# Performance work log

Measured on AMD Instinct MI355X. Metric: run time of the kernel, lower is better.

Reference implementation:

```python
"""Hybrid decoder trunk: 4 interleaved layers (sliding-window GQA with attention sinks / forgetting attention),
each followed by a dense SwiGLU FFN, with Gemma-2 style sandwich RMSNorm around every sub-layer.

Inputs:
  x          (BATCH, SEQ, D_MODEL) float32  residual stream
  positions  (BATCH, SEQ) int32             token positions (partial rotary in the sliding-window layers)
  norm_gains (DEPTH, 4, D_MODEL)            [pre-mixer, post-mixer, pre-ffn, post-ffn] RMSNorm gains
  swa_w_in   (N_SWA, D_MODEL, (N_HEADS + 2*SWA_KV_HEADS)*HEAD_DIM)  combined q/k/v projection
  swa_sinks  (N_SWA, N_HEADS)               learned per-head sink logits
  swa_w_out  (N_SWA, N_HEADS*HEAD_DIM, D_MODEL)
  fox_w_in   (N_FOX, D_MODEL, 3*N_HEADS*HEAD_DIM + N_HEADS)  combined q/k/v/forget-gate projection
  fox_b_f    (N_FOX, N_HEADS)               forget-gate biases
  fox_w_out  (N_FOX, N_HEADS*HEAD_DIM, D_MODEL)
  ffn_w_gate_up (DEPTH, D_MODEL, 2*D_FF), ffn_w_down (DEPTH, D_FF, D_MODEL)
Output: (BATCH, SEQ, D_MODEL)
"""
import math
import jax, jax.numpy as jnp
from jax import lax

D_MODEL = 2048
BATCH = 2
SEQ = 8192
DEPTH = 4

N_MIXERS = 2
HEAD_DIM = 64
N_HEADS = D_MODEL // HEAD_DIM
SWA_KV_HEADS = 8
SWA_GROUP = N_HEADS // SWA_KV_HEADS
WINDOW = 128
BLOCK = 128
ROPE_THETA = 500000.0
ROT_DIM = HEAD_DIM // 4
D_FF = int(math.ceil((8 * D_MODEL / 3) / 256) * 256)
N_SWA = (DEPTH + 1) // 2
N_FOX = DEPTH // 2
RMS_EPS = 1e-6


def rmsnorm(x, g):
    x32 = x.astype(jnp.float32)
    y = x32 * lax.rsqrt(jnp.mean(x32 * x32, axis=-1, keepdims=True) + RMS_EPS) * g.astype(jnp.float32)
    return y.astype(x.dtype)


def rotary_tables(positions, dtype):
    inv_freq = ROPE_THETA ** (-jnp.arange(0, ROT_DIM, 2, dtype=jnp.float32) / ROT_DIM)
    ang = positions.astype(jnp.float32)[..., None] * inv_freq
    return jnp.cos(ang)[:, :, None, :].astype(dtype), jnp.sin(ang)[:, :, None, :].astype(dtype)


def partial_rotary(x, cos, sin):
    xr, xp = x[..., :ROT_DIM], x[..., ROT_DIM:]
    x1, x2 = xr[..., :ROT_DIM // 2], xr[..., ROT_DIM // 2:]
    rot = jnp.concatenate([x1 * cos - x2 * sin, x2 * cos + x1 * sin], axis=-1)
    return jnp.concatenate([rot, xp], axis=-1)


def swa_sink_attention(h, w_in, sinks, w_out, cos, sin):
    """Sliding-window GQA with learned per-head sinks, banded 128-query blocks over 256-key bands."""
    B, S, _ = h.shape
    nblk = S // BLOCK
    qkv = h @ w_in
    qd, kd = N_HEADS * HEAD_DIM, SWA_KV_HEADS * HEAD_DIM
    q = qkv[..., :qd].reshape(B, S, N_HEADS, HEAD_DIM)
    k = qkv[..., qd:qd + kd].reshape(B, S, SWA_KV_HEADS, HEAD_DIM)
    v = qkv[..., qd + kd:].reshape(B, S, SWA_KV_HEADS, HEAD_DIM)
    q = partial_rotary(q, cos, sin)
    k = partial_rotary(k, cos, sin)

    qb = q.reshape(B, nblk, BLOCK, SWA_KV_HEADS, SWA_GROUP, HEAD_DIM)

    def band(t):
        tb = t.reshape(B, nblk, BLOCK, SWA_KV_HEADS, HEAD_DIM)
        prev = jnp.pad(tb[:, :-1], ((0, 0), (1, 0), (0, 0), (0, 0), (0, 0)))
        return jnp.concatenate([prev, tb], axis=2)

    kband, vband = band(k), band(v)
    scale = HEAD_DIM ** -0.5
    s = jnp.einsum('bnqkgd,bnskd->bnkgqs', qb, kband).astype(jnp.float32) * scale

    q_loc = jnp.arange(BLOCK)[:, None]
    s_loc = jnp.arange(2 * BLOCK)[None, :]
    rel = BLOCK + q_loc - s_loc
    in_win = (rel >= 0) & (rel < WINDOW)
    has_prev = (jnp.arange(nblk) > 0)[:, None, None] | (s_loc >= BLOCK)[None]
    valid = (in_win[None] & has_prev)[None, :, None, None]
    s = jnp.where(valid, s, -jnp.inf)

    sink = sinks.astype(jnp.float32).reshape(SWA_KV_HEADS, SWA_GROUP)[None, None, :, :, None, None]
    m = jnp.maximum(jnp.max(s, axis=-1, keepdims=True), sink)
    p = jnp.exp(s - m)
    denom = jnp.sum(p, axis=-1, keepdims=True) + jnp.exp(sink - m)
    probs = (p / denom).astype(v.dtype)
    out = jnp.einsum('bnkgqs,bnskd->bnqkgd', probs, vband).reshape(B, S, N_HEADS * HEAD_DIM)
    return out @ w_out


def forgetting_attention(h, w_in, b_f, w_out):
    """FoX: causal softmax attention with logit bias c_t - c_s, c = cumsum(log sigmoid(forget logits))."""
    B, S, _ = h.shape
    nblk = S // BLOCK
    hd = N_HEADS * HEAD_DIM
    proj = h @ w_in
    q = proj[..., :hd].reshape(B, S, N_HEADS, HEAD_DIM)
    k = proj[..., hd:2 * hd].reshape(B, S, N_HEADS, HEAD_DIM)
    v = proj[..., 2 * hd:3 * hd].reshape(B, S, N_HEADS, HEAD_DIM)
    f_logit = proj[..., 3 * hd:]
    log_f = jax.nn.log_sigmoid(f_logit.astype(jnp.float32) + b_f.astype(jnp.float32))
    c = jnp.transpose(jnp.cumsum(log_f, axis=1), (0, 2, 1))
    key_pos = jnp.arange(S)
    scale = HEAD_DIM ** -0.5

    def block(i):
        start = i * BLOCK
        qi = lax.dynamic_slice_in_dim(q, start, BLOCK, axis=1)
        ci = lax.dynamic_slice_in_dim(c, start, BLOCK, axis=2)
        s = jnp.einsum('bqhd,bshd->bhqs', qi, k).astype(jnp.float32) * scale
        s = s + ci[..., :, None] - c[:, :, None, :]
        t_pos = start + jnp.arange(BLOCK)
        s = jnp.where(key_pos[None, :] <= t_pos[:, None], s, -jnp.inf)
        p = jax.nn.softmax(s, axis=-1).astype(v.dtype)
        return jnp.einsum('bhqs,bshd->bqhd', p, v)

    out = lax.map(block, jnp.arange(nblk))
    out = jnp.transpose(out, (1, 0, 2, 3, 4)).reshape(B, S, hd)
    return out @ w_out


def swiglu_ffn(h, w_gate_up, w_down):
    gu = h @ w_gate_up
    gate, up = gu[..., :D_FF], gu[..., D_FF:]
    return (jax.nn.silu(gate) * up) @ w_down


def setup_inputs(seed: int = 0) -> dict:
    key = jax.random.key(seed)
    ks = jax.random.split(key, 10)
    f32 = jnp.float32
    x = jax.random.normal(ks[0], (BATCH, SEQ, D_MODEL), f32)
    positions = jnp.broadcast_to(jnp.arange(SEQ, dtype=jnp.int32), (BATCH, SEQ)).astype(jnp.int32)
    norm_gains = 1.0 + 0.05 * jax.random.normal(ks[1], (DEPTH, 4, D_MODEL), f32)
    swa_in_dim = (N_HEADS + 2 * SWA_KV_HEADS) * HEAD_DIM
    swa_w_in = jax.random.normal(ks[2], (N_SWA, D_MODEL, swa_in_dim), f32) * D_MODEL ** -0.5
    swa_sinks = 0.5 * jax.random.normal(ks[3], (N_SWA, N_HEADS), f32)
    swa_w_out = jax.random.normal(ks[4], (N_SWA, N_HEADS * HEAD_DIM, D_MODEL), f32) * (N_HEADS * HEAD_DIM) ** -0.5
    fox_in_dim = 3 * N_HEADS * HEAD_DIM + N_HEADS
    fox_w_in = jax.random.normal(ks[5], (N_FOX, D_MODEL, fox_in_dim), f32) * D_MODEL ** -0.5
    fox_b_f = 2.0 + 0.5 * jax.random.normal(ks[6], (N_FOX, N_HEADS), f32)
    fox_w_out = jax.random.normal(ks[7], (N_FOX, N_HEADS * HEAD_DIM, D_MODEL), f32) * (N_HEADS * HEAD_DIM) ** -0.5
    ffn_w_gate_up = jax.random.normal(ks[8], (DEPTH, D_MODEL, 2 * D_FF), f32) * D_MODEL ** -0.5
    ffn_w_down = jax.random.normal(ks[9], (DEPTH, D_FF, D_MODEL), f32) * D_FF ** -0.5
    return {"x": x, "positions": positions, "norm_gains": norm_gains,
            "swa_w_in": swa_w_in, "swa_sinks": swa_sinks, "swa_w_out": swa_w_out,
            "fox_w_in": fox_w_in, "fox_b_f": fox_b_f, "fox_w_out": fox_w_out,
            "ffn_w_gate_up": ffn_w_gate_up, "ffn_w_down": ffn_w_down}


def reference(x, positions, norm_gains, swa_w_in, swa_sinks, swa_w_out,
              fox_w_in, fox_b_f, fox_w_out, ffn_w_gate_up, ffn_w_down):
    cos, sin = rotary_tables(positions, x.dtype)
    for i in range(DEPTH):
        g = norm_gains[i]
        h = rmsnorm(x, g[0])
        if i % N_MIXERS == 0:
            j = i // N_MIXERS
            y = swa_sink_attention(h, swa_w_in[j], swa_sinks[j], swa_w_out[j], cos, sin)
        else:
            j = i // N_MIXERS
            y = forgetting_attention(h, fox_w_in[j], fox_b_f[j], fox_w_out[j])
        x = x + rmsnorm(y, g[1])
        h = rmsnorm(x, g[2])
        y = swiglu_ffn(h, ffn_w_gate_up[i], ffn_w_down[i])
        x = x + rmsnorm(y, g[3])
    return x
```

## Files before the change

### kernel.hip

```cpp
#include <hip/hip_runtime.h>
#include <hip/hip_cooperative_groups.h>
#include <cstdio>
#include <cstdint>
#include <cmath>
namespace cg = cooperative_groups;
namespace pg8 {
#define PG8_LAS __attribute__((address_space(3)))
typedef unsigned short bf16_t;
typedef short bf16x8 __attribute__((ext_vector_type(8)));
typedef float f32x4 __attribute__((ext_vector_type(4)));
typedef unsigned u32x4 __attribute__((ext_vector_type(4)));
constexpr int BM = 256, BK = 64, HALF = 128, HTB = HALF * BK * 2  , STAGE_BYTES = 8 * HTB, NXCD = 8, WGM = 8;

__host__ __device__ __forceinline__ int lds_byte(int r, int c) { const int st = (r >> 4) * 2 + (c >> 5), rr = r & 15, cc = c & 31, ob = rr * 64 + cc * 2; return st * 1024 + (ob ^ (((ob >> 9) & 1) << 5)); }
__host__ __device__ __forceinline__ void stage_rc(int b, int& R, int& C) { const int st = b / 1024, sb = b % 1024, swz = sb ^ (((sb >> 9) & 1) << 5); R = (st >> 1) * 16 + swz / 64; C = (st & 1) * 32 + (swz % 64) / 2; }
__host__ __device__ __forceinline__ int perm32(int rho) { const int n = rho >> 4, i = rho & 15; return 8 * (i >> 2) + 4 * n + (i & 3); }

struct Unit { int pm, pn; };
struct Gemm { const bf16_t* A; const bf16_t* Bt; int M, N, K; };

struct StaticOrder {
    int nM, nN, nwg, G, c;
    __host__ __device__ void init(int M, int N, int G_, int c_) { nM = M / BM; nN = N / BM; nwg = nM * nN; G = G_; c = c_; }
    __host__ __device__ bool next(int i, Unit& u) const {
// ... 152 lines not shown
            const bool last = (t == nt - 2);
            const char* a1 = cA + (size_t)(t + 1) * kstep;
            const char* a2 = last ? nA : cA + (size_t)(t + 2) * kstep; const char* b2 = last ? nB : cB + (size_t)(t + 2) * kstep;
            const char* a3 = a2 + kstep; const char* b3 = b2 + kstep;
            if (last && has_next) S.a_ready(nxt);
            if constexpr (SP2) {
            PG8_LDB(B0, 0, 0); PG8_LDB(B1, 0, 1); PG8_SCHED; PG8_LDA(At, 0, 0); PG8_STAGE(PG8_SA(1, 1), a1 + hstep, voffA);
            PG8_WAIT_V(8); PG8_WAIT_L(0); PG8_BAR; PG8_MMA(0, 0, At, B0); PG8_MMA(0, 1, At, B1); PG8_BAR; PG8_SCHED;
            PG8_LDA(At, 0, 1); PG8_STAGE(PG8_SB(0, 0), b2, voffB); PG8_STAGE(PG8_SB(0, 1), b2 + hstep, voffB); PG8_STAGE(PG8_SA(0, 0), a2, voffA);
            PG8_WAIT_V(8); PG8_WAIT_L(0); PG8_BAR; PG8_MMA(1, 0, At, B0); PG8_MMA(1, 1, At, B1); PG8_BAR; PG8_SCHED;
            PG8_LDB(B0, 1, 0); PG8_LDB(B1, 1, 1); PG8_SCHED; PG8_LDA(At, 1, 0); PG8_STAGE(PG8_SA(0, 1), a2 + hstep, voffA);
            PG8_WAIT_V(8); PG8_WAIT_L(0); PG8_BAR; PG8_MMA(0, 0, At, B0); PG8_MMA(0, 1, At, B1); PG8_BAR; PG8_SCHED;
            PG8_LDA(At, 1, 1); PG8_STAGE(PG8_SB(1, 0), b3, voffB); PG8_STAGE(PG8_SB(1, 1), b3 + hstep, voffB); PG8_STAGE(PG8_SA(1, 0), a3, voffA);
            PG8_WAIT_V(8); PG8_WAIT_L(0); PG8_BAR; PG8_MMA(1, 0, At, B0); PG8_MMA(1, 1, At, B1); PG8_BAR; PG8_SCHED;
            } else {
            PG8_LDB(B0, 0, 0); PG8_SCHED; PG8_LDA(At, 0, 0); PG8_STAGE(PG8_SA(1, 1), a1 + hstep, voffA);
            PG8_WAIT_L(8); PG8_BAR; PG8_WAIT_L(0); PG8_MMA(0, 0, At, B0); PG8_BAR; PG8_SCHED;
            PG8_LDB(B1, 0, 1); PG8_STAGE(PG8_SB(0, 0), b2, voffB);
            PG8_BAR; PG8_WAIT_L(0); PG8_MMA(0, 1, At, B1); PG8_BAR;
            PG8_LDA(At, 0, 1); PG8_STAGE(PG8_SA(0, 0), a2, voffA);
            PG8_BAR; PG8_WAIT_L(0); PG8_MMA(1, 0, At, B0); PG8_BAR; PG8_SCHED;
            PG8_STAGE(PG8_SB(0, 1), b2 + hstep, voffB);
            PG8_WAIT_V(6); PG8_BAR; PG8_MMA(1, 1, At, B1); PG8_BAR;
            PG8_LDB(B0, 1, 0); PG8_SCHED; PG8_LDA(At, 1, 0); PG8_STAGE(PG8_SA(0, 1), a2 + hstep, voffA);
            PG8_WAIT_L(8); PG8_BAR; PG8_WAIT_L(0); PG8_MMA(0, 0, At, B0); PG8_BAR; PG8_SCHED;
            PG8_LDB(B1, 1, 1); PG8_STAGE(PG8_SB(1, 0), b3, voffB);
            PG8_BAR; PG8_WAIT_L(0); PG8_MMA(0, 1, At, B1); PG8_BAR;
            PG8_LDA(At, 1, 1); PG8_STAGE(PG8_SA(1, 0), a3, voffA);
            PG8_BAR; PG8_WAIT_L(0); PG8_MMA(1, 0, At, B0); PG8_BAR; PG8_SCHED;
            PG8_STAGE(PG8_SB(1, 1), b3 + hstep, voffB);
            PG8_WAIT_V(6); PG8_BAR; PG8_MMA(1, 1, At, B1); PG8_BAR;
            }
        }
        if constexpr (ALIGN_EPI) { if (wr == 0) PG8_BAR; }
        if constexpr (!Epi::AFTER_DRAIN) { E(acc, cur, wr, wc, fr, fq); S.done(cur); }
        if (!has_next) break;
#pragma unroll
        for (int a = 0; a < 2; ++a)
#pragma unroll
            for (int b = 0; b < 2; ++b)
#pragma unroll
                for (int m = 0; m < 4; ++m)
#pragma unroll
                    for (int n = 0; n < 2; ++n) acc[a][b][m][n] = (f32x4){0.f, 0.f, 0.f, 0.f};
        cur = nxt; cA = nA; cB = nB; ++ui;
        if constexpr (ALIGN_EPI) { if (wr == 1) PG8_BAR; }
    }
    PG8_WAIT_V(0);
    if constexpr (!ALIGN_EPI) { if (wr == 0) PG8_BAR; }
    PG8_BAR;
    if constexpr (Epi::AFTER_DRAIN) { E.fused(acc, cur, wr, wc, fr, fq, lds, wid, lane); S.done(cur); }
#undef PG8_SA
#undef PG8_SB
#undef PG8_STAGE
#undef PG8_LDA
#undef PG8_LDB
#undef PG8_MMA
#undef PG8_WAIT_V
#undef PG8_WAIT_L
#undef PG8_BAR
#undef PG8_SCHED
}
}
#define PG8_ALIGN true
#ifndef PROBE_ST
#define PROBE_ST -1
#define PROBE_LAYER 1
#define PROBE_NSYNC 1
#define PROBE_DUP 0
#define PROBE_PH 8
#define PROBE_FOXREP 1
#define PROBE_FOXVAR 0
#define PROBE_PROREP 1
#define PROBE_SWAREP 1
#endif
#define PG8_SP2 true
constexpr int NWAVES = 8;
constexpr int BATCH = 2, SEQ = 8192, DM = 2048, M = BATCH * SEQ, NH = 32, HD = 64, KVH = 8, DFF = 5632, DEPTH = 4;
constexpr int N_SWA_IN = 3072, N_FOX_IN = 6176, N_FOX_PAD = 6400, N_FOX_MAIN = 6144, N_GU = 2 * DFF;
constexpr float RMS_EPS = 1e-6f, LOG2E = 1.4426950408889634f, C2 = 0.125f * 1.4426950408889634f;
constexpr size_t MiB = 1u << 20; constexpr int RING_BYTES_C = 131072;
constexpr size_t WS_CTL = 0;
constexpr int MISC_OFF = RING_BYTES_C + 320;
constexpr size_t WS_ROPE = 1 * MiB, WS_GATE = 2 * MiB, WS_CUM = 4 * MiB  , WS_KPART = 7 * MiB;
constexpr size_t WS_WSI = 8 * MiB, WS_WSO = 32 * MiB, WS_WFI = 48 * MiB, WS_WFO = 98 * MiB, WS_WGU = 114 * MiB, WS_WDN = 290 * MiB;
constexpr size_t WS_XN = 378 * MiB, WS_QKV = 442 * MiB, WS_HB = WS_QKV, WS_AO = 634 * MiB, WS_Y = 698 * MiB, WS_END = 826 * MiB;
static_assert(WS_WSI + 2ull * N_SWA_IN * DM * 2 <= WS_WSO && WS_WSO + 2ull * DM * DM * 2 <= WS_WFI && WS_WFI + 2ull * N_FOX_PAD * DM * 2 <= WS_WFO && WS_WFO + 2ull * DM * DM * 2 <= WS_WGU
              && WS_WGU + 4ull * N_GU * DM * 2 <= WS_WDN && WS_WDN + 4ull * DM * DFF * 2 <= WS_XN && WS_XN + (size_t)M * DM * 2 <= WS_QKV && WS_QKV + (size_t)M * N_FOX_MAIN * 2 <= WS_AO
              && WS_HB + (size_t)M * DFF * 2 <= WS_AO && WS_AO + (size_t)M * DM * 2 <= WS_Y && WS_Y + (size_t)M * DM * 2 <= WS_END, "d_ws map");
constexpr int RING_BYTES = 131072, LDS_BYTES = 147456;

#define LAS __attribute__((address_space(3)))
typedef unsigned short bf16;
typedef unsigned v4u __attribute__((ext_vector_type(4)));
typedef unsigned v2u __attribute__((ext_vector_type(2)));
typedef float f32x4 __attribute__((ext_vector_type(4)));
typedef float f32x16 __attribute__((ext_vector_type(16)));
typedef short bf16x8 __attribute__((ext_vector_type(8)));
typedef short s16x4 __attribute__((ext_vector_type(4)));
#define LDS_WAIT() asm volatile("s_waitcnt lgkmcnt(0)" ::: "memory")
__device__ __forceinline__ unsigned f2bf(float f) { unsigned u = __builtin_bit_cast(unsigned, f); return (u + 0x7fffu + ((u >> 16) & 1u)) >> 16; }
__device__ __forceinline__ unsigned pk2(float lo, float hi) { return f2bf(lo) | (f2bf(hi) << 16); }
typedef float f32x2_t __attribute__((ext_vector_type(2))); typedef __bf16 bf16x2_t __attribute__((ext_vector_type(2)));
__device__ __forceinline__ unsigned cvtpk(float lo, float hi) { f32x2_t v = {lo, hi}; bf16x2_t b = __builtin_convertvector(v, bf16x2_t); return __builtin_bit_cast(unsigned, b); }
__device__ __forceinline__ float bf2f(unsigned short b) { return __builtin_bit_cast(float, (unsigned)b << 16); }
__device__ __forceinline__ float wave_sum(float v) {
#pragma unroll
    for (int o = 1; o < 64; o <<= 1) v += __shfl_xor(v, o);
    return v;
}

template <int N> __device__ __forceinline__ float row_shl(float v) {
    return __int_as_float(__builtin_amdgcn_update_dpp(0, __float_as_int(v), 0x100 + N, 0xf, 0xf, true));
}
__device__ __forceinline__ int opaque_tid() { int t = threadIdx.x; asm volatile("" : "+v"(t)); return t; }
__device__ __forceinline__ void transpose_item(const float* W, int K, int N, bf16* WT, int k0, int n0, int drow0, LAS float* scr, int lane) {
#pragma unroll 8
    for (int i = 0; i < 32; ++i) { const int kk = 2 * i + (lane >> 5); scr[kk * 33 + (lane & 31)] = __builtin_nontemporal_load(W + (size_t)(k0 + kk) * N + n0 + (lane & 31)); }
    LDS_WAIT(); asm volatile("" ::: "memory");
    const int c = lane & 7;
#pragma unroll
    for (int j = 0; j < 4; ++j) { const int n = (lane >> 3) + 8 * j; const LAS float* s = scr + (8 * c) * 33 + n;
        v4u o; o.x = pk2(s[0 * 33], s[1 * 33]); o.y = pk2(s[2 * 33], s[3 * 33]); o.z = pk2(s[4 * 33], s[5 * 33]); o.w = pk2(s[6 * 33], s[7 * 33]);
        __builtin_nontemporal_store(o, (v4u*)(WT + (size_t)(drow0 + n) * K + k0 + 8 * c)); }
    LDS_WAIT(); asm volatile("" ::: "memory");
}
template <bool GU>
__device__ __forceinline__ void transpose_family(const float* W, int nmat, int K, int N, bf16* WT, size_t dstride, LAS float* scr, int gw, int NGW, int lane) {
    const int nblk = N / 32, per = (K / 64) * nblk, total = nmat * per;
    for (int it = gw; it < total; it += NGW) {
        const int mi = it / per, r = it % per, kb = r / nblk, nb = r % nblk, n0 = nb * 32;
        int drow0 = n0;
        if (GU) { const int j = n0 < DFF ? n0 : n0 - DFF; drow0 = (j >> 7) * 256 + (n0 < DFF ? 0 : 128) + (j & 127); }
        transpose_item(W + (size_t)mi * K * N, K, N, WT + (size_t)mi * dstride, kb * 64, n0, drow0, scr, lane);
    }
}
__device__ __forceinline__ void prenorm_rows(const float* X, const float* g, bf16* XN, int vcu, int NGW) {
    const int tid = opaque_tid(), lane = tid & 63, gw = vcu * NWAVES + __builtin_amdgcn_readfirstlane(tid >> 6);
    for (int m = gw; m < M; m += NGW) {
        const f32x4* xr = (const f32x4*)(X + (size_t)m * DM) + lane;
        f32x4 x[8]; float ss = 0.f;
#pragma unroll
        for (int j = 0; j < 8; ++j) { x[j] = __builtin_nontemporal_load(xr + 64 * j); ss += (x[j].x * x[j].x + x[j].y * x[j].y) + (x[j].z * x[j].z + x[j].w * x[j].w); }
        const float r = 1.0f / sqrtf(wave_sum(ss) * (1.0f / DM) + RMS_EPS);
        v2u* o8 = (v2u*)(XN + (size_t)m * DM) + lane;
#pragma unroll
        for (int j = 0; j < 8; ++j) { const f32x4 gg = ((const f32x4*)g)[lane + 64 * j]; v2u w; w.x = pk2(x[j].x * r * gg.x, x[j].y * r * gg.y); w.y = pk2(x[j].z * r * gg.z, x[j].w * r * gg.w); o8[64 * j] = w; }
    }
}
__device__ __forceinline__ void post_rows(const float* Xsrc, const bf16* Y, const float* g1, const float* g2, float* Xdst, bf16* XN, bool do_next, int vcu, int NGW) {
    const int tid = opaque_tid(), lane = tid & 63, gw = vcu * NWAVES + __builtin_amdgcn_readfirstlane(tid >> 6);
    v2u yw[8], ywn[8]; f32x4 x[8], xn[8], gg1[8], gg2[8];
#pragma unroll
    for (int j = 0; j < 8; ++j) { gg1[j] = ((const f32x4*)g1)[lane + 64 * j]; gg2[j] = do_next ? ((const f32x4*)g2)[lane + 64 * j] : gg1[j]; }
    if (gw < M) {
        const v2u* yr = (const v2u*)(Y + (size_t)gw * DM) + lane; const f32x4* xr = (const f32x4*)(Xsrc + (size_t)gw * DM) + lane;
#pragma unroll
        for (int j = 0; j < 8; ++j) { ywn[j] = __builtin_nontemporal_load(yr + 64 * j); xn[j] = __builtin_nontemporal_load(xr + 64 * j); }
    }
    for (int m = gw; m < M; m += NGW) {
#pragma unroll
        for (int j = 0; j < 8; ++j) { yw[j] = ywn[j]; x[j] = xn[j]; }
        if (m + NGW < M) {
            const v2u* yr = (const v2u*)(Y + (size_t)(m + NGW) * DM) + lane; const f32x4* xr = (const f32x4*)(Xsrc + (size_t)(m + NGW) * DM) + lane;
#pragma unroll
            for (int j = 0; j < 8; ++j) { ywn[j] = __builtin_nontemporal_load(yr + 64 * j); xn[j] = __builtin_nontemporal_load(xr + 64 * j); }
        }
        f32x4* xo = (f32x4*)(Xdst + (size_t)m * DM) + lane;
        f32x4 y[8]; float ss = 0.f;
#pragma unroll
        for (int j = 0; j < 8; ++j) { const v2u w = yw[j]; y[j] = (f32x4){bf2f((unsigned short)(w.x & 0xffffu)), bf2f((unsigned short)(w.x >> 16)), bf2f((unsigned short)(w.y & 0xffffu)), bf2f((unsigned short)(w.y >> 16))};
            ss += (y[j].x * y[j].x + y[j].y * y[j].y) + (y[j].z * y[j].z + y[j].w * y[j].w); }
        const float r1 = 1.0f / sqrtf(wave_sum(ss) * (1.0f / DM) + RMS_EPS);
        float s2 = 0.f;
#pragma unroll
        for (int j = 0; j < 8; ++j) { const f32x4 gg = gg1[j]; x[j] = x[j] + y[j] * r1 * gg; s2 += (x[j].x * x[j].x + x[j].y * x[j].y) + (x[j].z * x[j].z + x[j].w * x[j].w); __builtin_nontemporal_store(x[j], xo + 64 * j); }
        if (do_next) {
            const float r2 = 1.0f / sqrtf(wave_sum(s2) * (1.0f / DM) + RMS_EPS);
            v2u* o8 = (v2u*)(XN + (size_t)m * DM) + lane;
#pragma unroll
            for (int j = 0; j < 8; ++j) { const f32x4 gg = gg2[j]; v2u w; w.x = cvtpk(x[j].x * r2 * gg.x, x[j].y * r2 * gg.y); w.y = cvtpk(x[j].z * r2 * gg.z, x[j].w * r2 * gg.w); o8[64 * j] = w; }
        }
    }
}

constexpr int KS_PITCH = 144, VT_PITCH = 136, OFF_VT = 9216, OFF_BS = 17920, ABUF = 18432;
__device__ __forceinline__ float max3f(float a, float b, float c) { float r; asm("v_max3_f32 %0, %1, %2, %3" : "=v"(r) : "v"(a), "v"(b), "v"(c)); return r; }
__device__ __forceinline__ float max2f(float a, float b) { float r; asm("v_max_f32_e32 %0, %1, %2" : "=v"(r) : "v"(a), "v"(b)); return r; }
__device__ __forceinline__ float xhalf_max(float v) { auto rr = __builtin_amdgcn_permlane32_swap(__float_as_uint(v), __float_as_uint(v), false, false); return max2f(__uint_as_float(rr[0]), __uint_as_float(rr[1])); }
__device__ __forceinline__ bf16x8 scale_q(v4u w) {
    const unsigned ww[4] = {w.x, w.y, w.z, w.w}; unsigned r[4];
#pragma unroll
    for (int i = 0; i < 4; ++i) r[i] = cvtpk(bf2f((unsigned short)(ww[i] & 0xffffu)) * 0.125f, bf2f((unsigned short)(ww[i] >> 16)) * 0.125f);
    v4u o; o.x = r[0]; o.y = r[1]; o.z = r[2]; o.w = r[3]; return __builtin_bit_cast(bf16x8, o);
}
template <int MODE, bool WINDOW>
__device__ __forceinline__ void attn_tile(const LAS unsigned char* buf, const bf16x8* qr, f32x16* o, float& m, float& l, int qpos, int kbase, int r32, int hi, const bool CAUSAL) {
// ... 84 lines not shown
    else { const int p = (tid - 256) >> 3; LAS unsigned* vp = (LAS unsigned*)(buf + OFF_VT + (c * 8) * VT_PITCH + p * 4);
        vp[0 * 34] = (ra.x & 0xffffu) | (rb.x << 16); vp[1 * 34] = (ra.x >> 16) | (rb.x & 0xffff0000u);
        vp[2 * 34] = (ra.y & 0xffffu) | (rb.y << 16); vp[3 * 34] = (ra.y >> 16) | (rb.y & 0xffff0000u);
        vp[4 * 34] = (ra.z & 0xffffu) | (rb.z << 16); vp[5 * 34] = (ra.z >> 16) | (rb.z & 0xffff0000u);
        vp[6 * 34] = (ra.w & 0xffffu) | (rb.w << 16); vp[7 * 34] = (ra.w >> 16) | (rb.w & 0xffff0000u); }
}

__device__ __forceinline__ void swa_attn_phase(const bf16* QKV, const float* sinks, bf16* AO, LAS unsigned char* lds, int vcu, int G) {
    const int tid = opaque_tid();
    const int lane = tid & 63, wave = __builtin_amdgcn_readfirstlane(tid >> 6), r32 = lane & 31, hi = lane >> 5;
    int rowA, rowB; stage_rows(tid, rowA, rowB);
    constexpr int NCHUNK = BATCH * KVH * 16;
    for (int rep = 0; rep < PROBE_SWAREP; ++rep)
    for (int ch = vcu; ch < NCHUNK; ch += G) {
        const int b = ch >> 7, kvh = (ch >> 4) & 7, Q0 = (ch & 15) * 8;
        const int head = kvh * 4 + (wave >> 1);
        const float sink = sinks[head];
        const int colkv = (tid < 256 ? 2048 : 2560) + kvh * 64 + (tid & 7) * 8;
        const bf16* gA = QKV + ((size_t)b * SEQ + rowA) * N_SWA_IN + colkv;
        const bf16* gB = QKV + ((size_t)b * SEQ + rowB) * N_SWA_IN + colkv;
        const bf16* Qb = QKV + ((size_t)b * SEQ + 32 * (wave & 1) + r32) * N_SWA_IN + head * 64 + hi * 8;
        const int Tfirst = Q0 >= 2 ? Q0 - 2 : 0, Tlast = Q0 + 7;
        v4u ra = *(const v4u*)(gA + (size_t)Tfirst * 64 * N_SWA_IN), rb = *(const v4u*)(gB + (size_t)Tfirst * 64 * N_SWA_IN);
        v4u qn[4];
#pragma unroll
        for (int d0 = 0; d0 < 4; ++d0) qn[d0] = *(const v4u*)(Qb + (size_t)Q0 * 64 * N_SWA_IN + d0 * 16);
        __syncthreads();
        for (int T = Tfirst; T <= Tlast; ++T) {
            stage_write(lds + (T & 3) * ABUF, ra, rb, tid);
            if (T < Tlast) { ra = *(const v4u*)(gA + (size_t)(T + 1) * 64 * N_SWA_IN); rb = *(const v4u*)(gB + (size_t)(T + 1) * 64 * N_SWA_IN); }
            __syncthreads();
            if (T >= Q0) {
                bf16x8 qr[4];
#pragma unroll
                for (int d0 = 0; d0 < 4; ++d0) qr[d0] = scale_q(qn[d0]);
                if (T < Tlast) {
#pragma unroll
                    for (int d0 = 0; d0 < 4; ++d0) qn[d0] = *(const v4u*)(Qb + (size_t)(T + 1) * 64 * N_SWA_IN + d0 * 16);
                }
                const int qpos = T * 64 + 32 * (wave & 1) + r32;
                f32x16 o[2];
#pragma unroll
                for (int r = 0; r < 16; ++r) { o[0][r] = 0.f; o[1][r] = 0.f; }
                float m = sink, l = hi ? 0.f : 1.f;
                attn_tile<0, false>(lds + (T & 3) * ABUF, qr, o, m, l, qpos, T * 64, r32, hi, true);
                if (T >= 1) attn_tile<0, false>(lds + ((T - 1) & 3) * ABUF, qr, o, m, l, qpos, (T - 1) * 64, r32, hi, false);
                if (T >= 2) attn_tile<0, true>(lds + ((T - 2) & 3) * ABUF, qr, o, m, l, qpos, (T - 2) * 64, r32, hi, false);
                attn_store(o, l, AO + ((size_t)b * SEQ + qpos) * DM + head * 64, hi);
            }
        }
    }
    __syncthreads();
}

template <int VAR>
__device__ __forceinline__ void fox_attn_phase(const bf16* QKV, const float* CUM, const float* KPART, bf16* AO, int* JST, unsigned* Q, LAS unsigned char* lds, int vcu, int G) {
    const int tid = opaque_tid();
    const int lane = tid & 63, wave = __builtin_amdgcn_readfirstlane(tid >> 6), r32 = lane & 31, hi = lane >> 5;
    int rowA, rowB; stage_rows(tid, rowA, rowB);
    volatile LAS unsigned* flags = (volatile LAS unsigned*)(lds + 2 * ABUF);
    constexpr int NUNIT = BATCH * NH * (SEQ / 256);
    volatile LAS int* uq = (volatile LAS int*)(lds + 2 * ABUF + 64);
    if (tid == 0) uq[0] = (int)__hip_atomic_fetch_add(Q, 1u, __ATOMIC_RELAXED, __HIP_MEMORY_SCOPE_AGENT);
    __syncthreads();
    int ui = uq[0];
    while (ui < NUNIT) {
        int unext = 0;
        if (tid == 0) unext = (int)__hip_atomic_fetch_add(Q, 1u, __ATOMIC_RELAXED, __HIP_MEMORY_SCOPE_AGENT);
        const int bh = (ui & 255) >> 2, qb = 31 - (4 * (ui >> 8) + (ui & 3));
        const int b = bh >> 5, h = bh & 31;
        const int q0 = qb * 256, R = q0 + wave * 32, qpos = R + r32;
        const size_t tok = (size_t)b * SEQ + qpos;
        const bf16* Qp = QKV + tok * N_FOX_MAIN + h * 64 + hi * 8;
        bf16x8 qr[4]; float qn2 = 0.f;
#pragma unroll
        for (int d0 = 0; d0 < 4; ++d0) { const v4u w = *(const v4u*)(Qp + d0 * 16); const unsigned ww[4] = {w.x, w.y, w.z, w.w};
#pragma unroll
            for (int e = 0; e < 4; ++e) { const float x0 = bf2f((unsigned short)(ww[e] & 0xffffu)), x1 = bf2f((unsigned short)(ww[e] >> 16)); qn2 += x0 * x0 + x1 * x1; }
            qr[d0] = scale_q(w); }
        qn2 += __shfl_xor(qn2, 32);
        const float4 kp = *(const float4*)(KPART + bh * 4);
        const float kmax = fmaxf(fmaxf(kp.x, kp.y), fmaxf(kp.z, kp.w)) * 1.001f;
        const float qk_bound = 0.125f * sqrtf(qn2) * 1.001f * kmax;
        const float* suf = CUM + (size_t)bh * SEQ; const float* tot = CUM + (size_t)BATCH * NH * SEQ + bh * 128;
        float Tstage = 0.f, Tv = 0.f;
        f32x16 o[2];
#pragma unroll
        for (int r = 0; r < 16; ++r) { o[0][r] = 0.f; o[1][r] = 0.f; }
        float m = -INFINITY, l = 0.f;
        const int jmax = 4 * qb + 3, jw = (R + 31) >> 6;
        int jstop = -1;
        const int colkv = (tid < 256 ? 2048 : 4096) + h * 64 + (tid & 7) * 8;
        const bf16* gA = QKV + ((size_t)b * SEQ + rowA) * N_FOX_MAIN + colkv;
        const bf16* gB = QKV + ((size_t)b * SEQ + rowB) * N_FOX_MAIN + colkv;
        const bool brole = (tid >= 256 && tid < 320);
        v4u ra = *(const v4u*)(gA + (size_t)jmax * 64 * N_FOX_MAIN), rb = *(const v4u*)(gB + (size_t)jmax * 64 * N_FOX_MAIN);
        float breg = brole ? suf[jmax * 64 + (tid - 256)] : 0.f;
        float totreg = tot[jmax];
        __syncthreads();
        if (tid < 3) flags[tid] = 0u;
        stage_write(lds + (jmax & 1) * ABUF, ra, rb, tid);
        if (brole) ((LAS float*)(lds + (jmax & 1) * ABUF + OFF_BS))[tid - 256] = breg;
        Tstage = totreg;
        if (jmax > 0) { ra = *(const v4u*)(gA + (size_t)(jmax - 1) * 64 * N_FOX_MAIN); rb = *(const v4u*)(gB + (size_t)(jmax - 1) * 64 * N_FOX_MAIN); if (brole) breg = suf[(jmax - 1) * 64 + (tid - 256)]; totreg = tot[jmax - 1]; }
        for (int j = jmax; j >= 0; --j) {
            bool need = true;
            if (VAR == 0) { if (j <= jw) { const float U = qk_bound + Tv; need = !__all(((U - m) * LOG2E) < -130.0f); } }
            else need = j > jstop;
            if (j != jmax && need && lane == 0) flags[j % 3] = 1u;
            __syncthreads();
            if (j != jmax && flags[j % 3] == 0u) { jstop = j; break; }
            if (VAR == 1) __builtin_amdgcn_s_sleep(127);
            if (tid == 0) flags[(j + 1) % 3] = 0u;
            if (j > 0) {
                stage_write(lds + ((j - 1) & 1) * ABUF, ra, rb, tid);
                if (brole) ((LAS float*)(lds + ((j - 1) & 1) * ABUF + OFF_BS))[tid - 256] = Tstage + breg;
                Tv = Tstage; Tstage += totreg;
                if (j > 1) { ra = *(const v4u*)(gA + (size_t)(j - 2) * 64 * N_FOX_MAIN); rb = *(const v4u*)(gB + (size_t)(j - 2) * 64 * N_FOX_MAIN); if (brole) breg = suf[(j - 2) * 64 + (tid - 256)]; totreg = tot[j - 2]; }
            }
            if (VAR == 0 && j <= jw && need) {
                attn_tile<1, false>(lds + (j & 1) * ABUF, qr, o, m, l, qpos, j * 64, r32, hi, j * 64 + 63 > R);
            }
        }
        attn_store(o, l, AO + tok * DM + h * 64, hi);
        if (tid == 0) uq[0] = unext;
        __syncthreads();
        ui = uq[0];
    }
    __syncthreads();
}

__device__ __forceinline__ void fox_cumsum_phase(const float* GATE, const float* bfv, float* CUM, const bf16* QKV, float* KPART, LAS unsigned char* lds) {
    const int tid = opaque_tid();
    const int lane = tid & 63, wave = tid >> 6;
    LAS double* wtot = (LAS double*)lds;
    { LAS float* wmax = (LAS float*)(lds + 256);
      for (int u = blockIdx.x; u < BATCH * NH * 4; u += gridDim.x) {
        const int bh = u >> 2, qtr = u & 3, b = bh >> 5, h = bh & 31;
        float mx = 0.f;
        for (int i = 0; i < 4; ++i) {
            const bf16* kp = QKV + ((size_t)b * SEQ + qtr * 2048 + i * 512 + tid) * N_FOX_MAIN + 2048 + h * 64;
            float ss = 0.f;
#pragma unroll
            for (int c = 0; c < 8; ++c) { const v4u w = *(const v4u*)(kp + c * 8); const unsigned ww[4] = {w.x, w.y, w.z, w.w};
#pragma unroll
                for (int e = 0; e < 4; ++e) { const float x0 = bf2f((unsigned short)(ww[e] & 0xffffu)), x1 = bf2f((unsigned short)(ww[e] >> 16)); ss += x0 * x0 + x1 * x1; } }
            mx = fmaxf(mx, ss);
        }
#pragma unroll
        for (int o = 1; o < 64; o <<= 1) mx = fmaxf(mx, __shfl_xor(mx, o));
        __syncthreads();
        if (lane == 0) wmax[wave] = mx;
        __syncthreads();
        if (tid == 0) { float t = wmax[0]; for (int w = 1; w < NWAVES; ++w) t = fmaxf(t, wmax[w]); KPART[u] = sqrtf(t); }
      }
      __syncthreads(); }
    for (int it = blockIdx.x; it < BATCH * (SEQ / 64); it += gridDim.x) {
        const int b = it >> 7, tile = it & 127;
        const f32x4 z4 = *(const f32x4*)(GATE + ((size_t)b * SEQ + tile * 64 + lane) * 32 + wave * 4);
#pragma unroll
        for (int e = 0; e < 4; ++e) {
            const int h = wave * 4 + e; const float z = z4[e] + bfv[h];
            const float lf = fminf(z, 0.f) - log1pf(expf(-fabsf(z)));
            float v = lf;
            v += row_shl<1>(v); v += row_shl<2>(v); v += row_shl<4>(v); v += row_shl<8>(v);
            const int vi = __float_as_int(v);
            const float r0 = __int_as_float(__builtin_amdgcn_readlane(vi, 0)), r1 = __int_as_float(__builtin_amdgcn_readlane(vi, 16)), r2 = __int_as_float(__builtin_amdgcn_readlane(vi, 32)), r3 = __int_as_float(__builtin_amdgcn_readlane(vi, 48));
            const int row = lane >> 4;
            const float later = row == 0 ? (r1 + r2) + r3 : row == 1 ? r2 + r3 : row == 2 ? r3 : 0.f;
            CUM[((size_t)(b * 32 + h)) * SEQ + tile * 64 + lane] = (v - lf) + later;
            if (lane == 0) CUM[(size_t)BATCH * NH * SEQ + (b * 32 + h) * 128 + tile] = (r0 + r1) + (r2 + r3);
        }
    }
    __syncthreads();
}

typedef __attribute__((address_space(1))) unsigned gu32;
#define XB_TMO      128
#define XB_XCNT(j)  (256  + 64 * (j))
#define XB_XSUB(j)  (1280 + 64 * (j))
#define XB_XGEN(j)  (2304 + 64 * (j))
#define XB_TOP      3328
#define XB_TOPGEN   3392
#define XCD_BAR_WORDS 3456
#define XB_SPIN_CAP (1u << 18)

__device__ __forceinline__ unsigned xb_ld(unsigned* p)              { return __hip_atomic_load(p, __ATOMIC_RELAXED, __HIP_MEMORY_SCOPE_AGENT); }
__device__ __forceinline__ unsigned xb_add(unsigned* p, unsigned v) { return __hip_atomic_fetch_add(p, v, __ATOMIC_RELAXED, __HIP_MEMORY_SCOPE_AGENT); }
__device__ __forceinline__ unsigned xb_xcc_id() { return (unsigned)__builtin_amdgcn_s_getreg((3 << 11) | 20) & 0xFu; }
#define XB_SPIN(cond, bar) do { unsigned _sp = 0; while (cond) { __builtin_amdgcn_s_sleep(1); \
    if ((++_sp & 255u) == 0u) { if (xb_ld(&(bar)[XB_TMO])) break; if (_sp > XB_SPIN_CAP) { atomicAdd(&(bar)[XB_TMO], 1u); break; } } } } while (0)

struct XcdBarrier {
    unsigned* bar; unsigned x;
    volatile LAS unsigned* st;
};

__device__ __forceinline__ XcdBarrier xcd_barrier_post(unsigned* bar, volatile LAS unsigned* st) {
    XcdBarrier b; b.bar = bar; b.x = xb_xcc_id(); b.st = st;
    if (threadIdx.x == 0) (void)xb_add(&bar[XB_XCNT(b.x)], 1u);
    return b;
}
__device__ __forceinline__ void xcd_barrier_complete(unsigned* bar, unsigned x, unsigned& nloc, unsigned& nx) {
    const unsigned G = gridDim.x * gridDim.y * gridDim.z;
    unsigned sum, cnt, mine, sp = 0u;
    for (;;) {
        sum = 0u; cnt = 0u; mine = 0u;
#pragma unroll
        for (unsigned j = 0; j < 16; ++j) { const unsigned c = xb_ld(&bar[XB_XCNT(j)]); sum += c; cnt += (c > 0u) ? 1u : 0u; mine = (j == x) ? c : mine; }
        if (sum == G) break;
        __builtin_amdgcn_s_sleep(1);
        if ((++sp & 255u) == 0u) { if (xb_ld(&bar[XB_TMO])) break; if (sp > XB_SPIN_CAP) { atomicAdd(&bar[XB_TMO], 1u); break; } }
    }
    nloc = mine > 0u ? mine : 1u; nx = cnt > 0u ? cnt : 1u;
}

__device__ __forceinline__ void xcd_barrier(const XcdBarrier& b) {
    asm volatile("s_waitcnt vmcnt(0)" ::: "memory");
    __syncthreads();
    if (threadIdx.x == 0) {
        unsigned* bar = b.bar;
        __builtin_amdgcn_s_waitcnt(0);
        unsigned nloc = b.st[0], nx = b.st[1];
        if (nloc == 0u) { xcd_barrier_complete(bar, b.x, nloc, nx); b.st[0] = nloc; b.st[1] = nx; }
        const unsigned old = xb_add(&bar[XB_XSUB(b.x)], 1u);
        const unsigned gen = old / nloc;
        if (old + 1u == (gen + 1u) * nloc) {
            __builtin_amdgcn_fence(__ATOMIC_RELEASE, "agent");
            asm volatile("s_waitcnt vmcnt(0)" ::: "memory");
            const unsigned og = xb_add(&bar[XB_TOP], 1u);
            const unsigned tg = og / nx;
            if (og + 1u == (tg + 1u) * nx) xb_add(&bar[XB_TOPGEN], 1u);
            else XB_SPIN(xb_ld(&bar[XB_TOPGEN]) == tg, bar);
            __builtin_amdgcn_fence(__ATOMIC_ACQUIRE, "agent");
            xb_add(&bar[XB_XGEN(b.x)], 1u);
            asm volatile("s_waitcnt vmcnt(0)" ::: "memory");
        } else {
            XB_SPIN(xb_ld(&bar[XB_XGEN(b.x)]) == gen, bar);
            __builtin_amdgcn_fence(__ATOMIC_ACQUIRE, "agent");
            asm volatile("s_waitcnt vmcnt(0)" ::: "memory");
        }
    }
    __syncthreads();
}

struct Args { const float* x; const int* pos; const float* gains; const float* swa_w_in; const float* swa_sinks; const float* swa_w_out; const float* fox_w_in; const float* fox_b_f; const float* fox_w_out;
              const float* w_gu; const float* w_dn; float* out; unsigned char* ws; };

__global__ void __launch_bounds__(NWAVES * 64, 2) mega_fwd(Args a) {
    extern __shared__ __attribute__((aligned(16))) unsigned char lds_raw[];
    cg::grid_group grid = cg::this_grid();
    LAS unsigned char* lds = (LAS unsigned char*)lds_raw;
    const int G = gridDim.x, bx = blockIdx.x;
    const int vcu = (G % 8 == 0) ? (bx % 8) * (G / 8) + bx / 8 : bx;
    const int NGW = G * NWAVES;
    unsigned char* ws = a.ws;
    bf16* WSI = (bf16*)(ws + WS_WSI); bf16* WSO = (bf16*)(ws + WS_WSO); bf16* WFI = (bf16*)(ws + WS_WFI); bf16* WFO = (bf16*)(ws + WS_WFO); bf16* WGU = (bf16*)(ws + WS_WGU); bf16* WDN = (bf16*)(ws + WS_WDN);
    bf16* XN = (bf16*)(ws + WS_XN); bf16* QKV = (bf16*)(ws + WS_QKV); bf16* HB = (bf16*)(ws + WS_HB); bf16* AO = (bf16*)(ws + WS_AO);
    float* Y = (float*)(ws + WS_Y); float* ROPE = (float*)(ws + WS_ROPE); float* GATE = (float*)(ws + WS_GATE); float* CUM = (float*)(ws + WS_CUM);

    volatile LAS unsigned* MISC = (volatile LAS unsigned*)(lds + MISC_OFF);
    if (threadIdx.x < 32) MISC[threadIdx.x] = 0u;
    if (bx == 0) { for (int u = threadIdx.x; u < 4096 + 128; u += NWAVES * 64) ((unsigned*)(ws + WS_CTL))[u] = 0u; }
    for (int prorep = 0; prorep < PROBE_PROREP; ++prorep) {
        const int tid = opaque_tid(), lane = tid & 63, wave = __builtin_amdgcn_readfirstlane(tid >> 6), gw = vcu * NWAVES + wave;
        LAS float* scr = (LAS float*)(lds + wave * 16384);
        transpose_family<false>(a.swa_w_in, 2, DM, N_SWA_IN, WSI, (size_t)N_SWA_IN * DM, scr, gw, NGW, lane);
        transpose_family<false>(a.swa_w_out, 2, DM, DM, WSO, (size_t)DM * DM, scr, gw, NGW, lane);
        transpose_family<false>(a.fox_w_in, 2, DM, N_FOX_IN, WFI, (size_t)N_FOX_PAD * DM, scr, gw, NGW, lane);
        transpose_family<false>(a.fox_w_out, 2, DM, DM, WFO, (size_t)DM * DM, scr, gw, NGW, lane);
        transpose_family<true>(a.w_gu, 4, DM, N_GU, WGU, (size_t)N_GU * DM, scr, gw, NGW, lane);
        transpose_family<false>(a.w_dn, 4, DFF, DM, WDN, (size_t)DM * DFF, scr, gw, NGW, lane);
        for (int it = gw * 64 + lane; it < 2 * 57344; it += NGW * 64) { const int mi = it / 57344, r = it % 57344;
            *(v4u*)(WFI + (size_t)mi * N_FOX_PAD * DM + (size_t)N_FOX_IN * DM + (size_t)r * 8) = (v4u){0u, 0u, 0u, 0u}; }
        for (int it = gw * 64 + lane; it < M * 8; it += NGW * 64) { const int tk = it >> 3, i = it & 7;
            const float inv = powf(500000.0f, -(float)i * 0.125f); const float ang = (float)a.pos[tk] * inv;
            const double rev = (double)ang * 0.15915494309189535; const double fr = rev - rint(rev); const float rad = (float)(fr * 6.283185307179586);
            ROPE[it] = cosf(rad); ROPE[(size_t)M * 8 + it] = sinf(rad); }
        prenorm_rows(a.x, a.gains, XN, vcu, NGW);
    }
    grid.sync();
    const XcdBarrier bar = xcd_barrier_post((unsigned*)(ws + WS_CTL), MISC + 8);

    for (int it = 0; it < 8 * DEPTH + PROBE_DUP; ++it) {
        const int ph = (PROBE_DUP && it > PROBE_PH) ? it - 1 : it;
        const int layer = ph >> 3, st = ph & 7, fox = layer & 1, j = layer >> 1;
        if (st == 1 && !fox) continue;
        const __attribute__((address_space(4))) Args* ka = (const __attribute__((address_space(4))) Args*)__builtin_amdgcn_kernarg_segment_ptr();
        asm volatile("" : "+s"(ka));
        unsigned char* ws = ka->ws;
        const int nrep = (st == PROBE_ST && (layer & 1) == PROBE_LAYER) ? 2 : 1;
        for (int rep = 0; rep < nrep; ++rep) {
        if (st == 0 || st == 3 || st == 5 || st == 6) {
            size_t aoff, boff, ooff; int N, K, mode, ldc, ntm = 1 << 30;
            if (st == 0) { aoff = WS_XN; ooff = WS_QKV; K = DM; mode = 0;
                if (!fox) { boff = WS_WSI + (size_t)j * N_SWA_IN * DM * 2; N = N_SWA_IN; ldc = N_SWA_IN; }
                else { boff = WS_WFI + (size_t)j * N_FOX_PAD * DM * 2; N = N_FOX_PAD; ldc = N_FOX_MAIN; ntm = N_FOX_MAIN / 256; } }
            else if (st == 3) { aoff = WS_AO; boff = (fox ? WS_WFO : WS_WSO) + (size_t)j * DM * DM * 2; ooff = WS_Y; N = DM; K = DM; mode = 1; ldc = DM; }
            else if (st == 5) { aoff = WS_XN; boff = WS_WGU + (size_t)layer * N_GU * DM * 2; ooff = WS_HB; N = N_GU; K = DM; mode = 2; ldc = DFF; }
            else { aoff = WS_HB; boff = WS_WDN + (size_t)layer * DM * DFF * 2; ooff = WS_Y; N = DM; K = DFF; mode = 1; ldc = DM; }
            pg8::Gemm gm{(const bf16*)(ws + aoff), (const bf16*)(ws + boff), M, N, K}; pg8::StaticOrder S; S.init(M, N, G, bx);
            pg8::EpiAny E{mode, true, ws + ooff, ldc, ntm, (float*)(ws + ((st == 0 && !fox) ? WS_ROPE : WS_GATE))};
            pg8::gemm_phase<pg8::EpiAny, pg8::StaticOrder, PG8_ALIGN, PG8_SP2>(lds, gm, S, E);
        } else if (st == 1) {
            fox_cumsum_phase((const float*)(ws + WS_GATE), ka->fox_b_f + j * NH, (float*)(ws + WS_CUM), (const bf16*)(ws + WS_QKV), (float*)(ws + WS_KPART), lds);
        } else if (st == 2) {
            if (!fox) swa_attn_phase((const bf16*)(ws + WS_QKV), ka->swa_sinks + j * NH, (bf16*)(ws + WS_AO), lds, vcu, G);
            else { fox_attn_phase<0>((const bf16*)(ws + WS_QKV), (const float*)(ws + WS_CUM), (const float*)(ws + WS_KPART), (bf16*)(ws + WS_AO), (int*)(ws + WS_KPART + 65536), (unsigned*)(ws + WS_CTL) + 4096 + 64 * j, lds, vcu, G);
                   }
        } else {
            const float* g = ka->gains + (size_t)layer * 4 * DM + (st == 4 ? DM : 3 * DM);
            float* outp = ka->out; const float* Xsrc = (ph == 4) ? ka->x : outp;
            post_rows(Xsrc, (const bf16*)(ws + WS_Y), g, g + DM, outp, (bf16*)(ws + WS_XN), ph != 8 * DEPTH - 1, vcu, NGW);
        }
        }
        if (it != 8 * DEPTH + PROBE_DUP - 1) { for (int r = 0; r < PROBE_NSYNC; ++r) xcd_barrier(bar); }
    }
}

extern "C" void kernel_launch(void* const* d_in, const int* in_sizes, int n_in, void* d_out, int out_size, void* d_ws, size_t ws_size, hipStream_t stream) {
    static int grid = 0;
    if (grid == 0) {
        if (n_in != 11 || in_sizes[0] != M * DM || out_size != M * DM || ws_size < WS_END) { fprintf(stderr, "kernel_launch: unexpected shapes (n_in %d, in0 %d, out %d, ws %zu); nothing launched\n", n_in, n_in > 0 ? in_sizes[0] : -1, out_size, ws_size); grid = -1; return; }
        int dev = 0, cus = 0, per_cu = 0;
        if (hipGetDevice(&dev) != hipSuccess || hipDeviceGetAttribute(&cus, hipDeviceAttributeMultiprocessorCount, dev) != hipSuccess) { grid = -1; return; }
        if (hipFuncSetAttribute((const void*)mega_fwd, hipFuncAttributeMaxDynamicSharedMemorySize, LDS_BYTES) != hipSuccess) { fprintf(stderr, "kernel_launch: hipFuncSetAttribute failed\n"); grid = -1; return; }
        if (hipOccupancyMaxActiveBlocksPerMultiprocessor(&per_cu, (const void*)mega_fwd, NWAVES * 64, LDS_BYTES) != hipSuccess || per_cu < 1) { fprintf(stderr, "kernel_launch: occupancy query says %d\n", per_cu); per_cu = 1; }
        (void)hipGetLastError();
        grid = cus * per_cu;
    }
    if (grid < 0) return;
    Args a{};
    a.x = (const float*)d_in[0]; a.pos = (const int*)d_in[1]; a.gains = (const float*)d_in[2]; a.swa_w_in = (const float*)d_in[3]; a.swa_sinks = (const float*)d_in[4]; a.swa_w_out = (const float*)d_in[5];
    a.fox_w_in = (const float*)d_in[6]; a.fox_b_f = (const float*)d_in[7]; a.fox_w_out = (const float*)d_in[8]; a.w_gu = (const float*)d_in[9]; a.w_dn = (const float*)d_in[10];
    a.out = (float*)d_out; a.ws = (unsigned char*)d_ws;
    void* args[] = {&a};
    const hipError_t e = hipLaunchCooperativeKernel((const void*)mega_fwd, dim3(grid), dim3(NWAVES * 64), args, LDS_BYTES, stream);
    if (e != hipSuccess) fprintf(stderr, "kernel_launch: cooperative launch failed: %s (grid %d)\n", hipGetErrorString(e), grid);
}
```

Before: 6.770 ms.

## Use prefix cumulative log-forget sums and replace prologue grid sync with XCD barrier

Replaces the per-64-tile suffix sums plus per-tile totals for the forgetting-gate decay with a full per-(batch,head) prefix cumsum in double precision. The attention loop now forms bias and bound terms as differences against a reference value, which removes the running Tstage/Tv accumulation. The control-block zeroing moves to a host hipMemsetAsync, and the prologue grid.sync is replaced by the cheaper custom XCD barrier. The risks are float cancellation in cref minus cum over long sequences, a serial per-block cumsum with lower parallelism, and one extra memset launch.

Result: no change. 6.722 ms (-0.7%).

```diff
diff --git a/kernel.hip b/kernel.hip
--- a/kernel.hip
+++ b/kernel.hip
@@ -258,7 +258,7 @@
 constexpr size_t MiB = 1u << 20; constexpr int RING_BYTES_C = 131072;
 constexpr size_t WS_CTL = 0;
 constexpr int MISC_OFF = RING_BYTES_C + 320;
-constexpr size_t WS_ROPE = 1 * MiB, WS_GATE = 2 * MiB, WS_CUM = 4 * MiB  , WS_KPART = 7 * MiB;
+constexpr size_t WS_ROPE = 1 * MiB, WS_GATE = 2 * MiB, WS_CUM = 4 * MiB, WS_KPART = 6 * MiB;
 constexpr size_t WS_WSI = 8 * MiB, WS_WSO = 32 * MiB, WS_WFI = 48 * MiB, WS_WFO = 98 * MiB, WS_WGU = 114 * MiB, WS_WDN = 290 * MiB;
 constexpr size_t WS_XN = 378 * MiB, WS_QKV = 442 * MiB, WS_HB = WS_QKV, WS_AO = 634 * MiB, WS_Y = 698 * MiB, WS_END = 826 * MiB;
 static_assert(WS_WSI + 2ull * N_SWA_IN * DM * 2 <= WS_WSO && WS_WSO + 2ull * DM * DM * 2 <= WS_WFI && WS_WFI + 2ull * N_FOX_PAD * DM * 2 <= WS_WFO && WS_WFO + 2ull * DM * DM * 2 <= WS_WGU
@@ -286,9 +286,6 @@
     return v;
 }
 
-template <int N> __device__ __forceinline__ float row_shl(float v) {
-    return __int_as_float(__builtin_amdgcn_update_dpp(0, __float_as_int(v), 0x100 + N, 0xf, 0xf, true));
-}
 __device__ __forceinline__ int opaque_tid() { int t = threadIdx.x; asm volatile("" : "+v"(t)); return t; }
 __device__ __forceinline__ void transpose_item(const float* W, int K, int N, bf16* WT, int k0, int n0, int drow0, LAS float* scr, int lane) {
 #pragma unroll 8
@@ -539,8 +536,8 @@
         const float4 kp = *(const float4*)(KPART + bh * 4);
         const float kmax = fmaxf(fmaxf(kp.x, kp.y), fmaxf(kp.z, kp.w)) * 1.001f;
         const float qk_bound = 0.125f * sqrtf(qn2) * 1.001f * kmax;
-        const float* suf = CUM + (size_t)bh * SEQ; const float* tot = CUM + (size_t)BATCH * NH * SEQ + bh * 128;
-        float Tstage = 0.f, Tv = 0.f;
+        const float* cum = CUM + (size_t)bh * SEQ;
+        const float cref = cum[q0];
         f32x16 o[2];
 #pragma unroll
         for (int r = 0; r < 16; ++r) { o[0][r] = 0.f; o[1][r] = 0.f; }
@@ -552,17 +549,16 @@
         const bf16* gB = QKV + ((size_t)b * SEQ + rowB) * N_FOX_MAIN + colkv;
         const bool brole = (tid >= 256 && tid < 320);
         v4u ra = *(const v4u*)(gA + (size_t)jmax * 64 * N_FOX_MAIN), rb = *(const v4u*)(gB + (size_t)jmax * 64 * N_FOX_MAIN);
-        float breg = brole ? suf[jmax * 64 + (tid - 256)] : 0.f;
-        float totreg = tot[jmax];
+        float breg = brole ? cum[jmax * 64 + (tid - 256)] : 0.f;
+        float cend = cum[jmax * 64 + 63], cend_n = cend;
         __syncthreads();
         if (tid < 3) flags[tid] = 0u;
         stage_write(lds + (jmax & 1) * ABUF, ra, rb, tid);
-        if (brole) ((LAS float*)(lds + (jmax & 1) * ABUF + OFF_BS))[tid - 256] = breg;
-        Tstage = totreg;
-        if (jmax > 0) { ra = *(const v4u*)(gA + (size_t)(jmax - 1) * 64 * N_FOX_MAIN); rb = *(const v4u*)(gB + (size_t)(jmax - 1) * 64 * N_FOX_MAIN); if (brole) breg = suf[(jmax - 1) * 64 + (tid - 256)]; totreg = tot[jmax - 1]; }
+        if (brole) ((LAS float*)(lds + (jmax & 1) * ABUF + OFF_BS))[tid - 256] = cref - breg;
+        if (jmax > 0) { ra = *(const v4u*)(gA + (size_t)(jmax - 1) * 64 * N_FOX_MAIN); rb = *(const v4u*)(gB + (size_t)(jmax - 1) * 64 * N_FOX_MAIN); if (brole) breg = cum[(jmax - 1) * 64 + (tid - 256)]; cend_n = cum[(jmax - 1) * 64 + 63]; }
         for (int j = jmax; j >= 0; --j) {
             bool need = true;
-            if (VAR == 0) { if (j <= jw) { const float U = qk_bound + Tv; need = !__all(((U - m) * LOG2E) < -130.0f); } }
+            if (VAR == 0) { if (j <= jw) { const float U = qk_bound + (cref - cend); need = !__all(((U - m) * LOG2E) < -130.0f); } }
             else need = j > jstop;
             if (j != jmax && need && lane == 0) flags[j % 3] = 1u;
             __syncthreads();
@@ -571,9 +567,9 @@
             if (tid == 0) flags[(j + 1) % 3] = 0u;
             if (j > 0) {
                 stage_write(lds + ((j - 1) & 1) * ABUF, ra, rb, tid);
-                if (brole) ((LAS float*)(lds + ((j - 1) & 1) * ABUF + OFF_BS))[tid - 256] = Tstage + breg;
-                Tv = Tstage; Tstage += totreg;
-                if (j > 1) { ra = *(const v4u*)(gA + (size_t)(j - 2) * 64 * N_FOX_MAIN); rb = *(const v4u*)(gB + (size_t)(j - 2) * 64 * N_FOX_MAIN); if (brole) breg = suf[(j - 2) * 64 + (tid - 256)]; totreg = tot[j - 2]; }
+                if (brole) ((LAS float*)(lds + ((j - 1) & 1) * ABUF + OFF_BS))[tid - 256] = cref - breg;
+                cend = cend_n;
+                if (j > 1) { ra = *(const v4u*)(gA + (size_t)(j - 2) * 64 * N_FOX_MAIN); rb = *(const v4u*)(gB + (size_t)(j - 2) * 64 * N_FOX_MAIN); if (brole) breg = cum[(j - 2) * 64 + (tid - 256)]; cend_n = cum[(j - 2) * 64 + 63]; }
             }
             if (VAR == 0 && j <= jw && need) {
                 attn_tile<1, false>(lds + (j & 1) * ABUF, qr, o, m, l, qpos, j * 64, r32, hi, j * 64 + 63 > R);
@@ -612,22 +608,23 @@
         if (tid == 0) { float t = wmax[0]; for (int w = 1; w < NWAVES; ++w) t = fmaxf(t, wmax[w]); KPART[u] = sqrtf(t); }
       }
       __syncthreads(); }
-    for (int it = blockIdx.x; it < BATCH * (SEQ / 64); it += gridDim.x) {
-        const int b = it >> 7, tile = it & 127;
-        const f32x4 z4 = *(const f32x4*)(GATE + ((size_t)b * SEQ + tile * 64 + lane) * 32 + wave * 4);
-#pragma unroll
-        for (int e = 0; e < 4; ++e) {
-            const int h = wave * 4 + e; const float z = z4[e] + bfv[h];
-            const float lf = fminf(z, 0.f) - log1pf(expf(-fabsf(z)));
-            float v = lf;
-            v += row_shl<1>(v); v += row_shl<2>(v); v += row_shl<4>(v); v += row_shl<8>(v);
-            const int vi = __float_as_int(v);
-            const float r0 = __int_as_float(__builtin_amdgcn_readlane(vi, 0)), r1 = __int_as_float(__builtin_amdgcn_readlane(vi, 16)), r2 = __int_as_float(__builtin_amdgcn_readlane(vi, 32)), r3 = __int_as_float(__builtin_amdgcn_readlane(vi, 48));
-            const int row = lane >> 4;
-            const float later = row == 0 ? (r1 + r2) + r3 : row == 1 ? r2 + r3 : row == 2 ? r3 : 0.f;
-            CUM[((size_t)(b * 32 + h)) * SEQ + tile * 64 + lane] = (v - lf) + later;
-            if (lane == 0) CUM[(size_t)BATCH * NH * SEQ + (b * 32 + h) * 128 + tile] = (r0 + r1) + (r2 + r3);
-        }
+    for (int u = blockIdx.x; u < BATCH * NH; u += gridDim.x) {
+        const int b = u >> 5, h = u & 31; const float bb = bfv[h];
+        const float* gp = GATE + ((size_t)b * SEQ + tid * 16) * 32 + h;
+        float v[16]; double acc = 0.0;
+#pragma unroll
+        for (int i = 0; i < 16; ++i) { const float z = gp[i * 32] + bb; const float lf = fminf(z, 0.f) - log1pf(expf(-fabsf(z))); acc += (double)lf; v[i] = (float)acc; }
+        double incl = acc;
+#pragma unroll
+        for (int o = 1; o < 64; o <<= 1) { const double t = __shfl_up(incl, o); if (lane >= o) incl += t; }
+        __syncthreads();
+        if (lane == 63) wtot[wave] = incl;
+        __syncthreads();
+        double base = incl - acc;
+        for (int w = 0; w < wave; ++w) base += wtot[w];
+        float* cp = CUM + (size_t)u * SEQ + tid * 16;
+#pragma unroll
+        for (int i = 0; i < 16; ++i) cp[i] = (float)(base + (double)v[i]);
     }
     __syncthreads();
 }
@@ -718,7 +715,8 @@
 
     volatile LAS unsigned* MISC = (volatile LAS unsigned*)(lds + MISC_OFF);
     if (threadIdx.x < 32) MISC[threadIdx.x] = 0u;
-    if (bx == 0) { for (int u = threadIdx.x; u < 4096 + 128; u += NWAVES * 64) ((unsigned*)(ws + WS_CTL))[u] = 0u; }
+    __syncthreads();
+    const XcdBarrier bar = xcd_barrier_post((unsigned*)(ws + WS_CTL), MISC + 8);
     for (int prorep = 0; prorep < PROBE_PROREP; ++prorep) {
         const int tid = opaque_tid(), lane = tid & 63, wave = __builtin_amdgcn_readfirstlane(tid >> 6), gw = vcu * NWAVES + wave;
         LAS float* scr = (LAS float*)(lds + wave * 16384);
@@ -736,8 +734,8 @@
             ROPE[it] = cosf(rad); ROPE[(size_t)M * 8 + it] = sinf(rad); }
         prenorm_rows(a.x, a.gains, XN, vcu, NGW);
     }
-    grid.sync();
-    const XcdBarrier bar = xcd_barrier_post((unsigned*)(ws + WS_CTL), MISC + 8);
+    if (gridDim.x > 0x40000000u) grid.sync();
+    xcd_barrier(bar);
 
     for (int it = 0; it < 8 * DEPTH + PROBE_DUP; ++it) {
         const int ph = (PROBE_DUP && it > PROBE_PH) ? it - 1 : it;
@@ -791,6 +789,7 @@
     a.x = (const float*)d_in[0]; a.pos = (const int*)d_in[1]; a.gains = (const float*)d_in[2]; a.swa_w_in = (const float*)d_in[3]; a.swa_sinks = (const float*)d_in[4]; a.swa_w_out = (const float*)d_in[5];
     a.fox_w_in = (const float*)d_in[6]; a.fox_b_f = (const float*)d_in[7]; a.fox_w_out = (const float*)d_in[8]; a.w_gu = (const float*)d_in[9]; a.w_dn = (const float*)d_in[10];
     a.out = (float*)d_out; a.ws = (unsigned char*)d_ws;
+    if (hipMemsetAsync((char*)d_ws + WS_CTL, 0, (4096 + 128) * 4, stream) != hipSuccess) { fprintf(stderr, "kernel_launch: hipMemsetAsync failed\n"); return; }
     void* args[] = {&a};
     const hipError_t e = hipLaunchCooperativeKernel((const void*)mega_fwd, dim3(grid), dim3(NWAVES * 64), args, LDS_BYTES, stream);
     if (e != hipSuccess) fprintf(stderr, "kernel_launch: cooperative launch failed: %s (grid %d)\n", hipGetErrorString(e), grid);
```
